# Performance work log

Measured on AMD Instinct MI355X. Metric: run time of the kernel, lower is better.

Reference implementation:

```python
import jax, jax.numpy as jnp
from jax import lax

D_MODEL = 1024
BATCH = 8
SEQ = 4096
DEPTH = 2
DEC_BATCH = 32
DEC_SEQ = 1
PAST_LEN = 16384
PAGE_SIZE = 128

N_MIXERS = 2
N_HEADS = 16
HEAD_DIM = 64
N_KV_HEADS = 4
GQA_GROUP = N_HEADS // N_KV_HEADS
ROT_DIM = HEAD_DIM // 4
ROPE_THETA = 500000.0
IDX_HEADS = 8
IDX_DIM = 64
IDX_ROT = IDX_DIM // 4
TOPK_MAX = 256
Q_BLOCK = 128
POOL_WINDOWS = (2, 4, 8, 16)
POOL_GROUPS = len(POOL_WINDOWS)
POOL_CH = D_MODEL // POOL_GROUPS
POOL_BUF = max(POOL_WINDOWS) - 1
D_FF = 2816
LN_EPS = 1e-5
ALPHA = (2 * DEPTH) ** 0.25
BETA = (8 * DEPTH) ** -0.25
N_ATTN_LAYERS = (DEPTH + N_MIXERS - 1) // N_MIXERS
N_POOL_LAYERS = DEPTH // N_MIXERS
Q_COLS = N_HEADS * HEAD_DIM
KV_COLS = N_KV_HEADS * HEAD_DIM
QI_COLS = IDX_HEADS * IDX_DIM
D_IN_ATTN = Q_COLS + 2 * KV_COLS + QI_COLS + IDX_DIM + IDX_HEADS


def _layernorm(x, g, b):
    xf = x.astype(jnp.float32)
    mu = jnp.mean(xf, axis=-1, keepdims=True)
    var = jnp.mean(jnp.square(xf - mu), axis=-1, keepdims=True)
    y = (xf - mu) * lax.rsqrt(var + LN_EPS) * g.astype(jnp.float32) + b.astype(jnp.float32)
    return y.astype(x.dtype)


def _swiglu(x, w_i, w_o):
    h = jnp.einsum('btd,df->btf', x, w_i)
    gate, up = h[..., :D_FF], h[..., D_FF:]
    return jnp.einsum('btf,fd->btd', jax.nn.silu(gate) * up, w_o)


def _rope(x, pos, rot):
    half = rot // 2
    freqs = ROPE_THETA ** (-jnp.arange(half, dtype=jnp.float32) / half)
    ang = pos[:, None] * freqs[None, :]
    cos = jnp.cos(ang)[None, :, None, :]
    sin = jnp.sin(ang)[None, :, None, :]
    xr = x[..., :rot].astype(jnp.float32)
    x1, x2 = xr[..., :half], xr[..., half:]
    r = jnp.concatenate([x1 * cos - x2 * sin, x2 * cos + x1 * sin], axis=-1).astype(x.dtype)
    return jnp.concatenate([r, x[..., rot:]], axis=-1)


def _attn_project(x, w_in, pos):
    B, T, _ = x.shape
    p = jnp.einsum('btd,de->bte', x, w_in)
    o1 = Q_COLS
    o2 = o1 + KV_COLS
    o3 = o2 + KV_COLS
    o4 = o3 + QI_COLS
    o5 = o4 + IDX_DIM
    q = _rope(p[..., :o1].reshape(B, T, N_HEADS, HEAD_DIM), pos, ROT_DIM)
    k = _rope(p[..., o1:o2].reshape(B, T, N_KV_HEADS, HEAD_DIM), pos, ROT_DIM)
    v = p[..., o2:o3].reshape(B, T, N_KV_HEADS, HEAD_DIM)
    qi = _rope(p[..., o3:o4].reshape(B, T, IDX_HEADS, IDX_DIM), pos, IDX_ROT)
    ki = _rope(p[..., o4:o5][:, :, None, :], pos, IDX_ROT)[:, :, 0, :]
    wi = p[..., o5:]
    return q, k, v, qi, ki, wi


def _indexer_select(qi, wi, ki, qpos, topk):
    s = jnp.einsum('bqhd,bsd->bqhs', qi.astype(jnp.float32), ki.astype(jnp.float32)) * (IDX_DIM ** -0.5)
    score = jnp.einsum('bqhs,bqh->bqs', jax.nn.relu(s), wi.astype(jnp.float32) * (IDX_HEADS ** -0.5))
    kpos = jnp.arange(ki.shape[1], dtype=jnp.int32)
    causal = kpos[None, :] <= qpos[:, None]
    score = jnp.where(causal[None], score, -jnp.inf)
    _, idx = lax.top_k(score, topk)
    valid = idx <= qpos[None, :, None]
    return idx, valid


def _sparse_attend(q, ks, vs, valid):
    B, Q, _, _ = q.shape
    qg = q.reshape(B, Q, N_KV_HEADS, GQA_GROUP, HEAD_DIM)
    s = jnp.einsum('bqhgd,bqnhd->bqhgn', qg, ks).astype(jnp.float32) * (HEAD_DIM ** -0.5)
    s = jnp.where(valid[:, :, None, None, :], s, -jnp.inf)
    p = jax.nn.softmax(s, axis=-1).astype(vs.dtype)
    o = jnp.einsum('bqhgn,bqnhd->bqhgd', p, vs)
    return o.reshape(B, Q, N_HEADS * HEAD_DIM)


def _dsa_prompt(x, w_in, w_o):
    B, S, _ = x.shape
    pos_i = jnp.arange(S, dtype=jnp.int32)
    q, k, v, qi, ki, wi = _attn_project(x, w_in, pos_i.astype(jnp.float32))
    topk = min(TOPK_MAX, S // 4)
    nb = S // Q_BLOCK
    bidx = jnp.arange(B)[:, None, None]

    def to_blocks(a):
        return jnp.moveaxis(a.reshape((B, nb, Q_BLOCK) + a.shape[2:]), 1, 0)

    def block(args):
        qb, qib, wib, pb = args
        idx, valid = _indexer_select(qib, wib, ki, pb, topk)
        return _sparse_attend(qb, k[bidx, idx], v[bidx, idx], valid)

    out = lax.map(block, (to_blocks(q), to_blocks(qi), to_blocks(wi), pos_i.reshape(nb, Q_BLOCK)))
    out = jnp.moveaxis(out, 0, 1).reshape(B, S, N_HEADS * HEAD_DIM)
    return jnp.einsum('bte,ed->btd', out, w_o), k, v, ki


def _dsa_sample(x, ck, cv, cki, page_table, w_in, w_o):
    B, T, _ = x.shape
    n_pages = page_table.shape[1]
    P = n_pages * PAGE_SIZE
    pos_i = P + jnp.arange(T, dtype=jnp.int32)
    q, k, v, qi, ki, wi = _attn_project(x, w_in, pos_i.astype(jnp.float32))
    ki_past = cki[page_table].reshape(B, P, IDX_DIM)
    ki_all = jnp.concatenate([ki_past, ki], axis=1)
    topk = min(TOPK_MAX, (P + T) // 4)
    idx, valid = _indexer_select(qi, wi, ki_all, pos_i, topk)
    in_past = idx < P
    pidx = jnp.minimum(idx, P - 1)
    phys = jnp.take_along_axis(page_table, (pidx // PAGE_SIZE).reshape(B, -1), axis=1).reshape(idx.shape)
    off = pidx % PAGE_SIZE
    bidx = jnp.arange(B)[:, None, None]
    nidx = jnp.clip(idx - P, 0, T - 1)
    sel = in_past[..., None, None]
    ks = jnp.where(sel, ck[phys, off], k[bidx, nidx])
    vs = jnp.where(sel, cv[phys, off], v[bidx, nidx])
    out = _sparse_attend(q, ks, vs, valid)
    return jnp.einsum('bte,ed->btd', out, w_o), k, v, ki


def _multiscale_pool(x_ext, n_prefix, w_pool, scale):
    B, L, D = x_ext.shape
    xf = x_ext.astype(jnp.float32)
    cs = jnp.concatenate([jnp.zeros((B, 1, D), jnp.float32), jnp.cumsum(xf, axis=1)], axis=1)
    i = jnp.arange(n_prefix, L)
    diffs = []
    for g, w in enumerate(POOL_WINDOWS):
        sl = slice(g * POOL_CH, (g + 1) * POOL_CH)
        cs_g = cs[..., sl]
        lo = jnp.maximum(i + 1 - w, 0)
        cnt = (i + 1 - lo).astype(jnp.float32)
        mean = (cs_g[:, i + 1] - cs_g[:, lo]) / cnt[None, :, None]
        diffs.append(mean - xf[:, n_prefix:, sl])
    d = jnp.stack(diffs, axis=2).astype(x_ext.dtype)
    out = jnp.einsum('btgc,gce->btge', d, w_pool).reshape(B, L - n_prefix, D)
    return out * scale


def setup_inputs(seed: int = 0) -> dict:
    key = jax.random.key(seed)
    ks = jax.random.split(key, 20)
    f32 = jnp.float32
    n_pages = PAST_LEN // PAGE_SIZE
    n_used = DEC_BATCH * n_pages
    n_phys = n_used + n_used // 4
    page_table = jax.random.permutation(ks[0], n_phys)[:n_used].reshape(DEC_BATCH, n_pages).astype(jnp.int32)
    return {
        "x_prompt": jax.random.normal(ks[1], (BATCH, SEQ, D_MODEL), f32),
        "x_sample": jax.random.normal(ks[2], (DEC_BATCH, DEC_SEQ, D_MODEL), f32),
        "cache_k": jax.random.normal(ks[3], (N_ATTN_LAYERS, n_phys, PAGE_SIZE, N_KV_HEADS, HEAD_DIM), f32),
        "cache_v": jax.random.normal(ks[4], (N_ATTN_LAYERS, n_phys, PAGE_SIZE, N_KV_HEADS, HEAD_DIM), f32),
        "cache_kidx": jax.random.normal(ks[5], (N_ATTN_LAYERS, n_phys, PAGE_SIZE, IDX_DIM), f32),
        "state_pool": jax.random.normal(ks[6], (N_POOL_LAYERS, DEC_BATCH, POOL_BUF, D_MODEL), f32),
        "page_table": page_table,
        "ln_g": 1.0 + 0.02 * jax.random.normal(ks[7], (DEPTH, 3, D_MODEL), f32),
        "ln_b": 0.02 * jax.random.normal(ks[8], (DEPTH, 3, D_MODEL), f32),
        "ffn1_wi": jax.random.normal(ks[9], (DEPTH, D_MODEL, 2 * D_FF), f32) * D_MODEL ** -0.5,
        "ffn1_wo": jax.random.normal(ks[10], (DEPTH, D_FF, D_MODEL), f32) * (D_FF ** -0.5 * BETA),
        "ffn2_wi": jax.random.normal(ks[11], (DEPTH, D_MODEL, 2 * D_FF), f32) * D_MODEL ** -0.5,
        "ffn2_wo": jax.random.normal(ks[12], (DEPTH, D_FF, D_MODEL), f32) * (D_FF ** -0.5 * BETA),
        "attn_w_in": jax.random.normal(ks[13], (N_ATTN_LAYERS, D_MODEL, D_IN_ATTN), f32) * D_MODEL ** -0.5,
        "attn_w_o": jax.random.normal(ks[14], (N_ATTN_LAYERS, Q_COLS, D_MODEL), f32) * (Q_COLS ** -0.5 * BETA),
        "pool_w": jax.random.normal(ks[15], (N_POOL_LAYERS, POOL_GROUPS, POOL_CH, POOL_CH), f32) * (POOL_CH ** -0.5 * BETA),
        "pool_scale": 1.0 + 0.02 * jax.random.normal(ks[16], (N_POOL_LAYERS, D_MODEL), f32),
    }


def reference(x_prompt, x_sample, cache_k, cache_v, cache_kidx, state_pool, page_table,
              ln_g, ln_b, ffn1_wi, ffn1_wo, ffn2_wi, ffn2_wo,
              attn_w_in, attn_w_o, pool_w, pool_scale):
    yp, ys = x_prompt, x_sample
    kp_l, vp_l, kip_l, poolp_l = [], [], [], []
    ks_l, vs_l, kis_l, pools_l = [], [], [], []
    for l in range(DEPTH):
        j = l // N_MIXERS
        yp = _layernorm(ALPHA * yp + 0.5 * _swiglu(yp, ffn1_wi[l], ffn1_wo[l]), ln_g[l, 0], ln_b[l, 0])
        ys = _layernorm(ALPHA * ys + 0.5 * _swiglu(ys, ffn1_wi[l], ffn1_wo[l]), ln_g[l, 0], ln_b[l, 0])
        if l % N_MIXERS == 0:
            mp, kp, vp, kip = _dsa_prompt(yp, attn_w_in[j], attn_w_o[j])
            ms, kn, vn, kin = _dsa_sample(ys, cache_k[j], cache_v[j], cache_kidx[j], page_table,
                                          attn_w_in[j], attn_w_o[j])
            kp_l.append(kp); vp_l.append(vp); kip_l.append(kip)
            ks_l.append(kn); vs_l.append(vn); kis_l.append(kin)
        else:
            mp = _multiscale_pool(yp, 0, pool_w[j], pool_scale[j])
            poolp_l.append(yp[:, yp.shape[1] - POOL_BUF:])
            ext = jnp.concatenate([state_pool[j], ys], axis=1)
            ms = _multiscale_pool(ext, POOL_BUF, pool_w[j], pool_scale[j])
            pools_l.append(ext[:, ext.shape[1] - POOL_BUF:])
        yp = _layernorm(ALPHA * yp + mp, ln_g[l, 1], ln_b[l, 1])
        ys = _layernorm(ALPHA * ys + ms, ln_g[l, 1], ln_b[l, 1])
        yp = _layernorm(ALPHA * yp + 0.5 * _swiglu(yp, ffn2_wi[l], ffn2_wo[l]), ln_g[l, 2], ln_b[l, 2])
        ys = _layernorm(ALPHA * ys + 0.5 * _swiglu(ys, ffn2_wi[l], ffn2_wo[l]), ln_g[l, 2], ln_b[l, 2])
    return (yp, ys,
            jnp.stack(kp_l), jnp.stack(vp_l), jnp.stack(kip_l), jnp.stack(poolp_l),
            jnp.stack(ks_l), jnp.stack(vs_l), jnp.stack(kis_l), jnp.stack(pools_l))
```

## Files before the change

### kernel.hip

```cpp
#include <hip/hip_runtime.h>
#include <cstdio>
#include <cstdint>
#include <cmath>
namespace pg8 {
#define PG8_LAS __attribute__((address_space(3)))
typedef unsigned short bf16_t;
typedef short bf16x8 __attribute__((ext_vector_type(8)));
typedef float f32x4 __attribute__((ext_vector_type(4)));
typedef unsigned u32x4 __attribute__((ext_vector_type(4)));
constexpr int BM = 256, BK = 64, HALF = 128, HTB = HALF * BK * 2  , STAGE_BYTES = 8 * HTB, NXCD = 8, WGM = 8;

__host__ __device__ __forceinline__ int lds_byte(int r, int c) { const int st = (r >> 4) * 2 + (c >> 5), rr = r & 15, cc = c & 31, ob = rr * 64 + cc * 2; return st * 1024 + (ob ^ (((ob >> 9) & 1) << 5)); }
__host__ __device__ __forceinline__ void stage_rc(int b, int& R, int& C) { const int st = b / 1024, sb = b % 1024, swz = sb ^ (((sb >> 9) & 1) << 5); R = (st >> 1) * 16 + swz / 64; C = (st & 1) * 32 + (swz % 64) / 2; }
__host__ __device__ __forceinline__ int perm32(int rho) { const int n = rho >> 4, i = rho & 15; return 8 * (i >> 2) + 4 * n + (i & 3); }

struct Unit { int pm, pn; };
struct Gemm { const bf16_t* A; const bf16_t* Bt; int lda, ldb, K, a_pn_step; };

struct StaticOrder {
    int nM, nN, nwg, G, c;
    __host__ __device__ void init(int M, int N, int G_, int c_) { nM = M / BM; nN = N / BM; nwg = nM * nN; G = G_; c = c_; }
    __host__ __device__ bool next(int i, Unit& u) const {
        const long L = (long)i * G + c; if (L >= nwg) return false;
        int wgid = (int)L; { const int q = nwg / NXCD, r = nwg % NXCD, xcd = wgid % NXCD, off = wgid / NXCD; wgid = (xcd < r ? xcd * (q + 1) : r * (q + 1) + (xcd - r) * q) + off; }
// ... 408 lines not shown
        for (int r = 0; r < RL; ++r) {
            int m = m0 + r * NGW; if (m >= NR_) m = m0;
            extra[r] = nullptr;
            if (m < M) {
                prow[r] = (const float*)(wsb + WS_PRE) + (size_t)m * D;
                xf[r] = last ? outb + O_YP + (size_t)m * D : (float*)(wsb + WS_XA) + (size_t)m * D;
                xb[r] = last ? nullptr : (bf16*)(wsb + WS_XB) + (size_t)m * D;
                if (poolcopy && (m & (SEQ - 1)) >= SEQ - 15) extra[r] = outb + O_PP + ((size_t)(m >> 12) * 15 + ((m & (SEQ - 1)) - (SEQ - 15))) * D;
            } else {
                const int sr = m - M;
                prow[r] = (const float*)(wsb + WS_S + S_PRES) + (size_t)sr * D;
                xf[r] = last ? outb + O_YS + (size_t)sr * D : (float*)(wsb + WS_S + S_XS) + (size_t)sr * D;
                xb[r] = last ? nullptr : (bf16*)(wsb + WS_S + S_XSB) + (size_t)sr * D;
                if (poolcopy) extra[r] = outb + O_PS + ((size_t)sr * 15 + 14) * D;
            }
        }
        f32x4 v[RL][4]; float s[RL];
#pragma unroll
        for (int r = 0; r < RL; ++r) {
            const GAS f32x4* xr = (const GAS f32x4*)prow[r] + lane; s[r] = 0.f;
#pragma unroll
            for (int j = 0; j < 4; ++j) { v[r][j] = xr[64 * j]; }
        }
#pragma unroll
        for (int r = 0; r < RL; ++r)
#pragma unroll
            for (int j = 0; j < 4; ++j) s[r] += (v[r][j].x + v[r][j].y) + (v[r][j].z + v[r][j].w);
#pragma unroll
        for (int r = 0; r < RL; ++r) s[r] = wave_sum(s[r]);
        float s2[RL];
#pragma unroll
        for (int r = 0; r < RL; ++r) { const float mean = s[r] * (1.f / D); s2[r] = 0.f;
#pragma unroll
            for (int j = 0; j < 4; ++j) { v[r][j] = v[r][j] - mean; s2[r] += (v[r][j].x * v[r][j].x + v[r][j].y * v[r][j].y) + (v[r][j].z * v[r][j].z + v[r][j].w * v[r][j].w); } }
#pragma unroll
        for (int r = 0; r < RL; ++r) s2[r] = wave_sum(s2[r]);
#pragma unroll
        for (int j = 0; j < 4; ++j) {
            const f32x4 gg = *((const GAS f32x4*)g + lane + 64 * j), bb = *((const GAS f32x4*)b + lane + 64 * j);
#pragma unroll
            for (int r = 0; r < RL; ++r) {
                const float rstd = 1.f / sqrtf(s2[r] * (1.f / D) + LN_EPS);
                const f32x4 y = v[r][j] * rstd * gg + bb;
                *((GAS f32x4*)xf[r] + lane + 64 * j) = y;
                if (extra[r]) *((GAS f32x4*)extra[r] + lane + 64 * j) = y;
                if (xb[r]) { v2u w; w.x = pk2(y.x, y.y); w.y = pk2(y.z, y.w); *((GAS v2u*)xb[r] + lane + 64 * j) = w; }
            }
        }
    }
}

template <int W>
__device__ __forceinline__ void pool_seg(const float* X, bf16* Dst, int row0, int col) {
    const int t0 = row0 & (SEQ - 1);
    f32x4 ring[W]; f32x4 sum = (f32x4){0.f, 0.f, 0.f, 0.f};
#pragma unroll
    for (int k = 0; k < W; ++k) ring[k] = (f32x4){0.f, 0.f, 0.f, 0.f};
    if (t0 > 0) {
#pragma unroll
        for (int k = 1; k < W; ++k) { ring[k] = *(const f32x4*)(X + (size_t)(row0 - W + k) * D + col); sum = sum + ring[k]; }
    }
    for (int r = 0; r < 64; r += W) {
#pragma unroll
        for (int u = 0; u < W; ++u) {
            const int row = row0 + r + u; const int t = t0 + r + u;
            const f32x4 x = *(const f32x4*)(X + (size_t)row * D + col);
            sum = sum + x - ring[u];
            ring[u] = x;
            const float inv = 1.0f / (float)((t + 1 < W) ? t + 1 : W);
            const f32x4 d = sum * inv - x;
            v2u o; o.x = pk2(d.x, d.y); o.y = pk2(d.z, d.w); *(v2u*)(Dst + (size_t)row * D + col) = o;
        }
    }
}

template <int NT, class Desc>
__device__ __forceinline__ void sgemm32(const bf16* Xb, int lda, const bf16* Bt, int ldb, int K, int nitems, int wg, int nwg, LAS float* red, int tid, const Desc& dsc) {
    asm volatile("" : "+v"(tid));
    const int lane = tid & 63, wid = tid >> 6, r = lane & 31, h = lane >> 5;
    const int kper = K >> 3;
    LAS float* T = red + 8 * NT * 1024;
    for (int it = wg; it < nitems; it += nwg) {
        f32x16 acc[NT];
#pragma unroll
        for (int nt = 0; nt < NT; ++nt) acc[nt] = (f32x16){};
        const bf16* ap = Xb + (size_t)r * lda + dsc.aoff(it) + wid * kper + h * 8;
        const bf16* bp[NT];
#pragma unroll
        for (int nt = 0; nt < NT; ++nt) bp[nt] = Bt + (size_t)(dsc.ct(it, nt) * 32 + r) * ldb + wid * kper + h * 8;
        for (int k = 0; k < kper; k += 16) {
            const bf16x8 a = *(const bf16x8*)(ap + k);
#pragma unroll
            for (int nt = 0; nt < NT; ++nt) { const bf16x8 b = *(const bf16x8*)(bp[nt] + k); acc[nt] = __builtin_amdgcn_mfma_f32_32x32x16_bf16(a, b, acc[nt], 0, 0, 0); }
        }
#pragma unroll
        for (int nt = 0; nt < NT; ++nt)
#pragma unroll
            for (int rr = 0; rr < 16; ++rr) red[(wid * NT + nt) * 1024 + rr * 64 + lane] = acc[nt][rr];
        __syncthreads();
        for (int e = tid; e < NT * 1024; e += NTHREADS) {
            const int nt = e >> 10, x = e & 1023; float s = 0.f;
#pragma unroll
            for (int w = 0; w < 8; ++w) s += red[(w * NT + nt) * 1024 + x];
            const int rr = x >> 6, l = x & 63, j = l & 31, i = (rr & 3) + 8 * (rr >> 2) + 4 * (l >> 5);
            T[nt * 1056 + i * 33 + j] = s;
        }
        __syncthreads();
        dsc.epi(it, T, tid);
        __syncthreads();
    }
}
struct SDescG1 {
    bf16* GS;
    __device__ __forceinline__ int aoff(int) const { return 0; }
    __device__ __forceinline__ int ct(int it, int nt) const { return 8 * (it >> 2) + (it & 3) + 4 * nt; }
    __device__ __forceinline__ void epi(int it, const LAS float* T, int tid) const {
        for (int e = tid; e < 1024; e += NTHREADS) { const int i = e >> 5, j = e & 31; const float g = T[i * 33 + j], u = T[1056 + i * 33 + j];
            GS[i * FF + 128 * (it >> 2) + 32 * (it & 3) + j] = (bf16)f2bf(silu_f(g) * u); }
    }
};
struct SDescResid {
    const float* X; float* P; float s; const float* cs; int agroup;
    __device__ __forceinline__ int aoff(int it) const { return agroup ? 256 * (it >> 3) : 0; }
    __device__ __forceinline__ int ct(int it, int) const { return it; }
    __device__ __forceinline__ void epi(int it, const LAS float* T, int tid) const {
        for (int e = tid; e < 1024; e += NTHREADS) { const int i = e >> 5, j = e & 31, col = it * 32 + j; float a = T[i * 33 + j] * s; if (cs) a *= cs[col];
            P[i * D + col] = ALPHA * X[i * D + col] + a; }
    }
};
struct SDescProj {
    float *QS, *QIS, *WIS, *outK, *outV, *outKI; const f32x2* rope;
    __device__ __forceinline__ int aoff(int) const { return 0; }
    __device__ __forceinline__ int ct(int it, int) const { return it; }
    __device__ __forceinline__ void epi(int it, const LAS float* T, int tid) const {
        for (int e = tid; e < 1024; e += NTHREADS) {
            const int i = e >> 5, j = e & 31, col = it * 32 + j;
            if (col >= NPROJ) continue;
            float v = T[i * 33 + j];
            const bool rot_region = (col < 1280) || (col >= 1536 && col < 2112);
            if (rot_region && ((it & 1) == 0) && j < 16) {
                const int f = j & 7; const float x1 = T[i * 33 + f], x2 = T[i * 33 + f + 8]; const f32x2 cs = rope[f];
                v = (j < 8) ? (x1 * cs.x - x2 * cs.y) : (x2 * cs.x + x1 * cs.y);
            }
            if (col < 1024) QS[i * D + col] = v * QSCALE;
            else if (col < 1280) outK[i * KVW + col - 1024] = v;
            else if (col < 1536) outV[i * KVW + col - 1280] = v;
            else if (col < 2048) QIS[i * 512 + col - 1536] = v;
            else if (col < 2112) outKI[i * 64 + col - 2048] = v;
            else WIS[i * 8 + col - 2112] = v;
        }
    }
};

template <int NR>
__device__ __forceinline__ void select_row(const LAS float* Srow, int t, int lane, unsigned* maskrow) {
    float v[NR];
#pragma unroll
    for (int i = 0; i < NR; ++i) { const int key = i * 64 + lane; const float x = Srow[key] + 0.0f; v[i] = (key <= t) ? x : -INFINITY; }
#define SEL_CNT(OUT, PRED) do { int c_ = 0; _Pragma("unroll") for (int i_ = 0; i_ < NR; ++i_) c_ += __builtin_popcountll(__ballot(v[i_] PRED)); OUT = c_; } while (0)
    float T = -INFINITY; int need = 0;
    if (t + 1 > TOPK) {
        float mn = INFINITY, mx = -INFINITY;
#pragma unroll
        for (int i = 0; i < NR; ++i) { mx = fmaxf(mx, v[i]); mn = fminf(mn, (v[i] == -INFINITY) ? INFINITY : v[i]); }
        float lo = wave_min(mn), hi = wave_max(mx);
        int c; SEL_CNT(c, >= hi);
        if (c >= TOPK) T = hi;
        else {
            T = lo;
            for (int itn = 0; itn < 400; ++itn) {
                const float mid = lo + (hi - lo) * 0.5f;
                if (!(mid > lo) || !(mid < hi)) { T = lo; break; }
                SEL_CNT(c, >= mid);
                if (c == TOPK) { T = mid; break; }
                if (c > TOPK) lo = mid; else hi = mid;
                T = lo;
            }
        }
        int cgt; SEL_CNT(cgt, > T);
        need = TOPK - cgt;
    }
#undef SEL_CNT
    unsigned mlo = 0u, mhi = 0u;
#pragma unroll
    for (int i = 0; i < NR; ++i) {
        const bool gt = v[i] > T; bool eq = (v[i] == T) && (need > 0);
        unsigned long long meq = __ballot(eq); int k = __builtin_popcountll(meq);
        if (k > need) { eq = eq && (mbcnt64(meq) < need); meq = __ballot(eq); k = need; }
        need -= k;
        const unsigned long long m = __ballot(gt) | meq;
        { const unsigned m0_ = (unsigned)m, m1_ = (unsigned)(m >> 32); asm volatile("v_writelane_b32 %0, %1, %2" : "+v"(mlo) : "s"(m0_), "n"(i)); asm volatile("v_writelane_b32 %0, %1, %2" : "+v"(mhi) : "s"(m1_), "n"(i)); }
    }
    v2u mw; mw.x = mlo; mw.y = mhi;
    *((v2u*)maskrow + lane) = mw;
}
__device__ __forceinline__ void index_select_phase(const bf16* QIb, const bf16* KIb, const float* WIf, unsigned* MASK,
                                                   LAS float* S, int wg, int nwg, int tid) {
    const int wid = __builtin_amdgcn_readfirstlane(tid >> 6);
    const int ngroups = M / 8;
    for (int rd = 0; rd * nwg < ngroups; ++rd) {
        { int l_ = tid; asm volatile("" : "+v"(l_)); tid = l_; }
        const int lane = tid & 63, r = lane & 31, hh = lane >> 5;
        const int o = rd * nwg + ((rd & 1) ? (nwg - 1 - wg) : wg);
        if (o < ngroups) {
            const int qg = o >> 3, b = o & 7, t0 = qg * 8, rb = b * SEQ + t0;
            const int nkt = (t0 + 8 + 31) >> 5;
            bf16x8 A[2][4]; float W[2][16];
            const bf16* kbase = KIb + (size_t)(b * SEQ + r) * 64 + hh * 8;
            bf16x8 Bn[4];
            if (wid < nkt) {
#pragma unroll
                for (int d0 = 0; d0 < 4; ++d0) Bn[d0] = *(const bf16x8*)(kbase + (size_t)wid * 32 * 64 + d0 * 16);
            }
#pragma unroll
            for (int mt = 0; mt < 2; ++mt) {
#pragma unroll
                for (int d0 = 0; d0 < 4; ++d0) A[mt][d0] = *(const bf16x8*)(QIb + (size_t)(rb + 4 * mt + (r >> 3)) * 512 + (r & 7) * 64 + d0 * 16 + hh * 8);
#pragma unroll
                for (int rr = 0; rr < 16; ++rr) W[mt][rr] = WIf[(size_t)(rb + 4 * mt + (rr >> 2)) * 8 + (rr & 3) + 4 * hh] * WSCALE;
            }
            for (int kt = wid; kt < nkt; kt += 8) {
                bf16x8 Bf[4];
#pragma unroll
                for (int d0 = 0; d0 < 4; ++d0) Bf[d0] = Bn[d0];
                if (kt + 8 < nkt) {
#pragma unroll
                    for (int d0 = 0; d0 < 4; ++d0) Bn[d0] = *(const bf16x8*)(kbase + (size_t)(kt + 8) * 32 * 64 + d0 * 16);
                }
#pragma unroll
                for (int mt = 0; mt < 2; ++mt) {
                    f32x16 acc = (f32x16){};
#pragma unroll
                    for (int d0 = 0; d0 < 4; ++d0) acc = __builtin_amdgcn_mfma_f32_32x32x16_bf16(A[mt][d0], Bf[d0], acc, 0, 0, 0);
                    float sc[4];
#pragma unroll
                    for (int qq = 0; qq < 4; ++qq) {
                        float a = 0.f;
#pragma unroll
                        for (int e = 0; e < 4; ++e) a += fmaxf(acc[4 * qq + e], 0.f) * W[mt][4 * qq + e];
                        const auto rr2 = __builtin_amdgcn_permlane32_swap(__float_as_uint(a), __float_as_uint(a), false, false);
                        sc[qq] = __uint_as_float(rr2[0]) + __uint_as_float(rr2[1]);
                    }
                    const float v0 = hh ? sc[2] : sc[0], v1 = hh ? sc[3] : sc[1];
                    S[(4 * mt + 2 * hh) * 4096 + kt * 32 + r] = v0;
                    S[(4 * mt + 2 * hh + 1) * 4096 + kt * 32 + r] = v1;
                }
            }
        }
        __syncthreads();
        if (o < ngroups) {
            int lane_s = lane; asm volatile("" : "+v"(lane_s));
            const int qg = o >> 3, b = o & 7, t = qg * 8 + wid;
            unsigned* mrow = MASK + ((size_t)b * SEQ + t) * 128;
            const LAS float* Srow = S + wid * 4096;
            if (t < 1024) select_row<16>(Srow, t, lane_s, mrow);
            else if (t < 2048) select_row<32>(Srow, t, lane_s, mrow);
            else if (t < 3072) select_row<48>(Srow, t, lane_s, mrow);
            else select_row<64>(Srow, t, lane_s, mrow);
        }
        __syncthreads();
    }
}

template <class KR, class VR>
__device__ __forceinline__ void gather_attend(const LAS float* qf, const LAS int* keys, LAS float* pl, int cnt, const KR& kr, const VR& vr, bf16* orow  , int lane) {
    float s[4][4];
#pragma unroll
    for (int c = 0; c < 4; ++c) {
        const int slot = lane + 64 * c; const bool valid = slot < cnt;
        const int key = keys[valid ? slot : 0];
        const float* kp = kr(key);
        float a[4] = {0.f, 0.f, 0.f, 0.f};
#pragma unroll 4
        for (int d4 = 0; d4 < 16; ++d4) {
            const f32x4 kv = *(const f32x4*)(kp + 4 * d4);
#pragma unroll
            for (int g = 0; g < 4; ++g) { const f32x4 qv = *(const LAS f32x4*)(qf + g * 64 + 4 * d4); a[g] += (kv.x * qv.x + kv.y * qv.y) + (kv.z * qv.z + kv.w * qv.w); }
        }
#pragma unroll
        for (int g = 0; g < 4; ++g) s[c][g] = valid ? a[g] : -INFINITY;
    }
    float linv[4];
#pragma unroll
    for (int g = 0; g < 4; ++g) {
        const float mx = wave_max(fmaxf(fmaxf(s[0][g], s[1][g]), fmaxf(s[2][g], s[3][g])));
        float sum = 0.f;
#pragma unroll
        for (int c = 0; c < 4; ++c) { const float p = __builtin_amdgcn_exp2f(s[c][g] - mx); sum += p; pl[g * 256 + lane + 64 * c] = p; }
        linv[g] = 1.0f / wave_sum(sum);
    }
    LDS_WAIT(); asm volatile("" ::: "memory");
    float o[4] = {0.f, 0.f, 0.f, 0.f};
    for (int slot = 0; slot < cnt; ++slot) {
        const int key = keys[slot];
        const float vv = vr(key)[lane];
#pragma unroll
        for (int g = 0; g < 4; ++g) o[g] += pl[g * 256 + slot] * vv;
    }
#pragma unroll
    for (int g = 0; g < 4; ++g) orow[g * 64 + lane] = (bf16)f2bf(o[g] * linv[g]);
    LDS_WAIT(); asm volatile("" ::: "memory");
}
struct RowPlain { const float* base; __device__ __forceinline__ const float* operator()(int key) const { return base + (size_t)key * KVW; } };
struct RowPaged { const float* cache; const float* newrow; const int* pt; int j;
    __device__ __forceinline__ const float* operator()(int key) const {
        if (key >= PAST) return newrow;
        const int phys = pt[key >> 7];
        return cache + ((size_t)(phys * PAGE + (key & (PAGE - 1))) * NKV + j) * 64;
    } };

__device__ __forceinline__ void attn_gather_phase(const bf16* Qb, const float* outK, const float* outV, const unsigned short* LIST, bf16* Ob, LAS unsigned char* lds, int wg, int nwg, int tid) {
    asm volatile("" : "+v"(tid));
    const int lane = tid & 63, wid = tid >> 6;
    LAS float* qf = (LAS float*)(lds + wid * 8192); LAS int* keys = (LAS int*)(lds + wid * 8192 + 1024); LAS float* pl = (LAS float*)(lds + wid * 8192 + 2048);
    const int j = wid & 3;
    for (int pr = wg; pr < M / 2; pr += nwg) {
        const int row = pr * 2 + (wid >> 2); const int b = row >> 12, t = row & (SEQ - 1);
        const int cnt = (t + 1 < TOPK) ? t + 1 : TOPK;
#pragma unroll
        for (int g = 0; g < 4; ++g) qf[g * 64 + lane] = bf2f(Qb[(size_t)row * D + (4 * j + g) * 64 + lane]);
#pragma unroll
        for (int c = 0; c < 4; ++c) keys[lane + 64 * c] = (lane + 64 * c < cnt) ? (int)LIST[(size_t)row * 256 + lane + 64 * c] : 0;
        LDS_WAIT(); asm volatile("" ::: "memory");
        RowPlain kr{outK + (size_t)b * SEQ * KVW + j * 64}, vr{outV + (size_t)b * SEQ * KVW + j * 64};
        gather_attend(qf, keys, pl, cnt, kr, vr, Ob + (size_t)row * D + 4 * j * 64, lane);
    }
}

__device__ __forceinline__ void sample_scores_phase(const float* QIS, const float* WIS, const float* cki, const float* kinew, const int* ptab, float* SC, LAS unsigned char* lds, int wg, int nwg, int tid) {
    asm volatile("" : "+v"(tid));
    const int lane = tid & 63, wid = tid >> 6;
    LAS float* qs = (LAS float*)(lds + wid * 4096);
    for (int it = wg * NWAVES + wid; it < SBT * NPAGES; it += nwg * NWAVES) {
        const int b = it >> 7, pg = it & 127;
#pragma unroll
        for (int i = 0; i < 8; ++i) qs[i * 64 + lane] = QIS[b * 512 + i * 64 + lane];
        if (lane < 8) qs[512 + lane] = WIS[b * 8 + lane] * WSCALE;
        LDS_WAIT(); asm volatile("" ::: "memory");
        const int phys = ptab[b * NPAGES + pg];
#pragma unroll
        for (int kk = 0; kk < 2; ++kk) {
            const int key = lane + 64 * kk;
            const float* kp = cki + ((size_t)phys * PAGE + key) * 64;
            float dot[8] = {0.f, 0.f, 0.f, 0.f, 0.f, 0.f, 0.f, 0.f};
#pragma unroll 4
            for (int d4 = 0; d4 < 16; ++d4) {
                const f32x4 kv = *(const f32x4*)(kp + 4 * d4);
#pragma unroll
                for (int h = 0; h < 8; ++h) { const f32x4 qv = *(const LAS f32x4*)(qs + h * 64 + 4 * d4); dot[h] += (kv.x * qv.x + kv.y * qv.y) + (kv.z * qv.z + kv.w * qv.w); }
            }
            float sc = 0.f;
#pragma unroll
            for (int h = 0; h < 8; ++h) sc += fmaxf(dot[h], 0.f) * qs[512 + h];
            SC[(size_t)b * SCLD + pg * PAGE + key] = sc;
        }
        LDS_WAIT(); asm volatile("" ::: "memory");
    }
    if (wg == nwg - 1 && tid < SBT) {
        const int b = tid; float sc = 0.f;
        for (int h = 0; h < 8; ++h) { float dsum = 0.f; for (int d = 0; d < 64; ++d) dsum += QIS[b * 512 + h * 64 + d] * kinew[b * 64 + d]; sc += fmaxf(dsum, 0.f) * WIS[b * 8 + h] * WSCALE; }
        SC[(size_t)b * SCLD + PAST] = sc;
    }
}

#define SS_CNT(OUT, PRED) do { int c_ = 0; _Pragma("unroll") for (int i_ = 0; i_ < 33; ++i_) c_ += __builtin_popcountll(__ballot(v[i_] PRED)); \
        if (lane == 0) cw[par * 8 + wid] = c_; __syncthreads(); int t_ = 0; _Pragma("unroll") for (int w_ = 0; w_ < 8; ++w_) t_ += cw[par * 8 + w_]; par ^= 1; OUT = t_; } while (0)
__device__ __forceinline__ void sample_select_attend(int b, const float* SC, const float* QS, const float* ck, const float* cv, const float* knew, const float* vnew, const int* ptab,
                                                     bf16* OS, LAS unsigned char* lds, int tid) {
    asm volatile("" : "+v"(tid));
    const int lane = tid & 63, wid = tid >> 6;
    LAS int* cw = (LAS int*)(lds);
    LAS float* cwf = (LAS float*)(lds);
    LAS int* keysL = (LAS int*)(lds + 1024);
    float v[33];
#pragma unroll
    for (int i = 0; i < 33; ++i) { const int key = i * NTHREADS + tid; v[i] = (key < NKEYS_S) ? SC[(size_t)b * SCLD + key] + 0.0f : -INFINITY; }
    float mn = INFINITY, mx = -INFINITY;
#pragma unroll
    for (int i = 0; i < 33; ++i) { mx = fmaxf(mx, v[i]); mn = fminf(mn, (v[i] == -INFINITY) ? INFINITY : v[i]); }
    mn = wave_min(mn); mx = wave_max(mx);
    if (lane == 0) { cwf[16 + wid] = mn; cwf[24 + wid] = mx; }
    if (tid == 0) cw[32] = 0;
    __syncthreads();
    float lo = cwf[16], hi = cwf[24];
#pragma unroll
    for (int w = 1; w < 8; ++w) { lo = fminf(lo, cwf[16 + w]); hi = fmaxf(hi, cwf[24 + w]); }
    int par = 0; int c; float T;
    SS_CNT(c, >= hi);
    if (c >= TOPK) T = hi;
    else {
        T = lo;
        for (int itn = 0; itn < 400; ++itn) {
            const float mid = lo + (hi - lo) * 0.5f;
            if (!(mid > lo) || !(mid < hi)) { T = lo; break; }
            SS_CNT(c, >= mid);
            if (c == TOPK) { T = mid; break; }
            if (c > TOPK) lo = mid; else hi = mid;
            T = lo;
        }
    }
    int cgt; SS_CNT(cgt, > T);
    int need = TOPK - cgt;
    int ceq; SS_CNT(ceq, == T);
#pragma unroll
    for (int i = 0; i < 33; ++i) {
        const bool sel = v[i] > T; const unsigned long long m = __ballot(sel);
        if (m) { int bs = 0; if (lane == 0) bs = atomicAdd((int*)&cw[32], __builtin_popcountll(m)); bs = __builtin_amdgcn_readfirstlane(bs);
// ... 567 lines not shown
```

Measured before the change: 4.019 ms.

## Use LDS histogram to bracket top-k threshold before bisection in index selection

Top-k selection per query row now builds a 4096-bin histogram of the indexer scores in the row's LDS scratch using atomics. A wave-wide prefix scan finds the bin that holds the k-th largest value, which narrows the bisection range to about three bins. The bisection is capped at 14 float steps and then falls back to an integer-key bisection. When the threshold hits exactly k, a simpler mask-building path skips the tie handling. This is meant to cut the many full-row ballot/popcount passes of the old bisection, at the cost of LDS atomic traffic, extra registers, and overwriting the score row in place. The SEL_KEY, SEL_UNKEY and SEL_BISECT macros are defined twice.

```diff
diff --git a/kernel.hip b/kernel.hip
--- a/kernel.hip
+++ b/kernel.hip
@@ -584,44 +584,130 @@
     }
 };
 
+#define SEL_KEY(x) ({ const unsigned u_ = __float_as_uint(x); u_ ^ ((u_ >> 31) ? 0xffffffffu : 0x80000000u); })
+#define SEL_UNKEY(k) ({ const unsigned k_ = (k); __uint_as_float(k_ ^ ((k_ >> 31) ? 0x80000000u : 0xffffffffu)); })
+#define SEL_BISECT() do { T = lo; bool done_ = false; \
+        for (int itn = 0; itn < 14; ++itn) { \
+            const float mid = lo + (hi - lo) * 0.5f; \
+            if (!(mid > lo) || !(mid < hi)) { T = lo; done_ = true; break; } \
+            SEL_CNT(c, >= mid); \
+            if (c == TOPK) { T = mid; exact = true; done_ = true; break; } \
+            if (c > TOPK) lo = mid; else hi = mid; \
+            T = lo; } \
+        if (!done_) { unsigned lk = SEL_KEY(lo), hk = SEL_KEY(hi); \
+            while (hk - lk > 1u) { const unsigned mk = lk + ((hk - lk) >> 1); const float mid = SEL_UNKEY(mk); \
+                SEL_CNT(c, >= mid); \
+                if (c == TOPK) { T = mid; exact = true; done_ = true; break; } \
+                if (c > TOPK) lk = mk; else hk = mk; } \
+            if (!done_) T = SEL_UNKEY(lk); } } while (0)
+__device__ __forceinline__ int wave_incl_scan(int x, int lane) {
+#define DPP_SHR(v, n) __builtin_amdgcn_update_dpp(0, (v), 0x110 + (n), 0xf, 0xf, true)
+    x += DPP_SHR(x, 1); x += DPP_SHR(x, 2); x += DPP_SHR(x, 4); x += DPP_SHR(x, 8);
+#undef DPP_SHR
+    const int t0 = __builtin_amdgcn_readlane(x, 15), t1 = __builtin_amdgcn_readlane(x, 31), t2 = __builtin_amdgcn_readlane(x, 47);
+    const int r = lane >> 4;
+    return x + ((r > 0) ? t0 : 0) + ((r > 1) ? t1 : 0) + ((r > 2) ? t2 : 0);
+}
+#define SEL_KEY(x) ({ const unsigned u_ = __float_as_uint(x); u_ ^ ((u_ >> 31) ? 0xffffffffu : 0x80000000u); })
+#define SEL_UNKEY(k) ({ const unsigned k_ = (k); __uint_as_float(k_ ^ ((k_ >> 31) ? 0x80000000u : 0xffffffffu)); })
+#define SEL_BISECT() do { T = lo; bool done_ = false; \
+        for (int itn = 0; itn < 14; ++itn) { \
+            const float mid = lo + (hi - lo) * 0.5f; \
+            if (!(mid > lo) || !(mid < hi)) { T = lo; done_ = true; break; } \
+            SEL_CNT(c, >= mid); \
+            if (c == TOPK) { T = mid; exact = true; done_ = true; break; } \
+            if (c > TOPK) lo = mid; else hi = mid; \
+            T = lo; } \
+        if (!done_) { unsigned lk = SEL_KEY(lo), hk = SEL_KEY(hi); \
+            while (hk - lk > 1u) { const unsigned mk = lk + ((hk - lk) >> 1); const float mid = SEL_UNKEY(mk); \
+                SEL_CNT(c, >= mid); \
+                if (c == TOPK) { T = mid; exact = true; done_ = true; break; } \
+                if (c > TOPK) lk = mk; else hk = mk; } \
+            if (!done_) T = SEL_UNKEY(lk); } } while (0)
 template <int NR>
-__device__ __forceinline__ void select_row(const LAS float* Srow, int t, int lane, unsigned* maskrow) {
+__device__ __forceinline__ void select_row(LAS float* Srow, int t, int lane, unsigned* maskrow) {
     float v[NR];
 #pragma unroll
-    for (int i = 0; i < NR; ++i) { const int key = i * 64 + lane; const float x = Srow[key] + 0.0f; v[i] = (key <= t) ? x : -INFINITY; }
+    for (int i = 0; i < NR; ++i) { const int key = i * 64 + lane; const float x = Srow[key] + 0.0f; v[i] = (i < NR - 16 || key <= t) ? x : -INFINITY; }
 #define SEL_CNT(OUT, PRED) do { int c_ = 0; _Pragma("unroll") for (int i_ = 0; i_ < NR; ++i_) c_ += __builtin_popcountll(__ballot(v[i_] PRED)); OUT = c_; } while (0)
-    float T = -INFINITY; int need = 0;
+    float T = -INFINITY; int need = 0; bool exact = true;
     if (t + 1 > TOPK) {
-        float mn = INFINITY, mx = -INFINITY;
-#pragma unroll
-        for (int i = 0; i < NR; ++i) { mx = fmaxf(mx, v[i]); mn = fminf(mn, (v[i] == -INFINITY) ? INFINITY : v[i]); }
-        float lo = wave_min(mn), hi = wave_max(mx);
-        int c; SEL_CNT(c, >= hi);
-        if (c >= TOPK) T = hi;
-        else {
-            T = lo;
-            for (int itn = 0; itn < 400; ++itn) {
-                const float mid = lo + (hi - lo) * 0.5f;
-                if (!(mid > lo) || !(mid < hi)) { T = lo; break; }
-                SEL_CNT(c, >= mid);
-                if (c == TOPK) { T = mid; break; }
-                if (c > TOPK) lo = mid; else hi = mid;
+        float mx = -INFINITY;
+#pragma unroll
+        for (int i = 0; i < NR; ++i) mx = fmaxf(mx, v[i]);
+        float hi = wave_max(mx), lo = wave_min(v[0]);
+        bool bracketed = false; int c = 0;
+        if (hi > lo) {
+            const float scale = 4095.0f / (hi - lo), off = -lo * scale;
+            LAS unsigned* hist = (LAS unsigned*)Srow;
+            asm volatile("s_waitcnt lgkmcnt(0)" ::: "memory");
+#pragma unroll
+            for (int j = 0; j < 16; ++j) *(LAS v4u*)(hist + (j * 64 + lane) * 4) = (v4u){0u, 0u, 0u, 0u};
+#pragma unroll
+            for (int i = 0; i < NR; ++i) { const unsigned bn = (unsigned)__builtin_amdgcn_fmed3f(__builtin_fmaf(v[i], scale, off), 0.0f, 4095.0f); __hip_atomic_fetch_add(hist + bn, 1u, __ATOMIC_RELAXED, __HIP_MEMORY_SCOPE_WORKGROUP); }
+            asm volatile("s_waitcnt lgkmcnt(0)" ::: "memory");
+            const int hb = 4032 - 64 * lane;
+            v4u h[16]; int g[16]; int tot = 0;
+#pragma unroll
+            for (int j = 0; j < 16; ++j) { h[j] = *(const LAS v4u*)(hist + hb + 4 * j); g[j] = (int)(h[j].x + h[j].y + h[j].z + h[j].w); tot += g[j]; }
+            const int incl = wave_incl_scan(tot, lane), pre = incl - tot;
+            const unsigned long long cross = __ballot(pre < TOPK && incl >= TOPK);
+            if (cross) {
+                const int Lx = __builtin_ctzll(cross);
+                int cum = pre, jx = 0; bool found = false;
+#pragma unroll
+                for (int j = 15; j >= 0; --j) { const bool hit = !found && (cum + g[j] >= TOPK); if (hit) { jx = j; found = true; } if (!found) cum += g[j]; }
+                const v4u hq = *(const LAS v4u*)(hist + hb + 4 * jx);
+                int kx = 3; { const int q3 = (int)hq.w, q2 = (int)hq.z, q1 = (int)hq.y;
+                    if (cum + q3 >= TOPK) kx = 3; else { cum += q3; if (cum + q2 >= TOPK) kx = 2; else { cum += q2; if (cum + q1 >= TOPK) kx = 1; else { cum += q1; kx = 0; } } } }
+                const int bstar = __builtin_amdgcn_readlane(hb + 4 * jx + kx, Lx);
+                if (bstar > 0) {
+                    const float inv = (hi - lo) * (1.0f / 4095.0f);
+                    float blo = lo + ((float)bstar - 1.0f) * inv, bhi = lo + ((float)bstar + 2.0f) * inv;
+                    const float e0 = lo + ((float)bstar - 0.001f) * inv;
+                    if (e0 > blo && e0 < bhi) { SEL_CNT(c, >= e0); if (c == TOPK) { T = e0; bracketed = true; } else if (c > TOPK) blo = e0; else bhi = e0; }
+                    if (!bracketed) { lo = blo; hi = bhi; }
+                    else { lo = hi = T; }
+                    if (!bracketed) {
+                        T = lo; exact = false;
+                        SEL_BISECT();
+                        bracketed = true;
+                    }
+                }
+            }
+        }
+        if (!bracketed) {
+            float mn = INFINITY;
+#pragma unroll
+            for (int i = 0; i < NR; ++i) mn = fminf(mn, (v[i] == -INFINITY) ? INFINITY : v[i]);
+            lo = wave_min(mn); hi = wave_max(mx);
+            SEL_CNT(c, >= hi); exact = false;
+            if (c >= TOPK) T = hi;
+            else {
                 T = lo;
-            }
-        }
-        int cgt; SEL_CNT(cgt, > T);
-        need = TOPK - cgt;
-    }
+                SEL_BISECT();
+            }
+        }
+        if (!exact) { int cgt; SEL_CNT(cgt, > T); need = TOPK - cgt; }
+    } else { T = -3.0e38f; }
 #undef SEL_CNT
     unsigned mlo = 0u, mhi = 0u;
-#pragma unroll
-    for (int i = 0; i < NR; ++i) {
-        const bool gt = v[i] > T; bool eq = (v[i] == T) && (need > 0);
-        unsigned long long meq = __ballot(eq); int k = __builtin_popcountll(meq);
-        if (k > need) { eq = eq && (mbcnt64(meq) < need); meq = __ballot(eq); k = need; }
-        need -= k;
-        const unsigned long long m = __ballot(gt) | meq;
-        { const unsigned m0_ = (unsigned)m, m1_ = (unsigned)(m >> 32); asm volatile("v_writelane_b32 %0, %1, %2" : "+v"(mlo) : "s"(m0_), "n"(i)); asm volatile("v_writelane_b32 %0, %1, %2" : "+v"(mhi) : "s"(m1_), "n"(i)); }
+    if (exact) {
+#pragma unroll
+        for (int i = 0; i < NR; ++i) {
+            const unsigned long long m = __ballot(v[i] >= T);
+            { const unsigned m0_ = (unsigned)m, m1_ = (unsigned)(m >> 32); asm volatile("s_nop 4\n\tv_writelane_b32 %0, %2, %4\n\tv_writelane_b32 %1, %3, %4" : "+v"(mlo), "+v"(mhi) : "s"(m0_), "s"(m1_), "n"(i)); }
+        }
+    } else {
+#pragma unroll
+        for (int i = 0; i < NR; ++i) {
+            const bool gt = v[i] > T; bool eq = (v[i] == T) && (need > 0);
+            unsigned long long meq = __ballot(eq); int k = __builtin_popcountll(meq);
+            if (k > need) { eq = eq && (mbcnt64(meq) < need); meq = __ballot(eq); k = need; }
+            need -= k;
+            const unsigned long long m = __ballot(gt) | meq;
+            { const unsigned m0_ = (unsigned)m, m1_ = (unsigned)(m >> 32); asm volatile("s_nop 4\n\tv_writelane_b32 %0, %2, %4\n\tv_writelane_b32 %1, %3, %4" : "+v"(mlo), "+v"(mhi) : "s"(m0_), "s"(m1_), "n"(i)); }
+        }
     }
     v2u mw; mw.x = mlo; mw.y = mhi;
     *((v2u*)maskrow + lane) = mw;
@@ -684,7 +770,7 @@
             int lane_s = lane; asm volatile("" : "+v"(lane_s));
             const int qg = o >> 3, b = o & 7, t = qg * 8 + wid;
             unsigned* mrow = MASK + ((size_t)b * SEQ + t) * 128;
-            const LAS float* Srow = S + wid * 4096;
+            LAS float* Srow = S + wid * 4096;
             if (t < 1024) select_row<16>(Srow, t, lane_s, mrow);
             else if (t < 2048) select_row<32>(Srow, t, lane_s, mrow);
             else if (t < 3072) select_row<48>(Srow, t, lane_s, mrow);
```

Result: faster. 3.913 ms (-2.6%).
